# Performance work log

Hardware: AMD Instinct MI355X
Metric: run time of the kernel (lower is better)

The kernel has to match this reference:

```python
import math, functools
import numpy as np
import jax
import jax.numpy as jnp
from jax import lax

D_MODEL = 1024
BATCH = 2
SEQ = 8192
DEPTH = 2
DEC_BATCH = 128
DEC_SEQ = 4
PAST_LEN = 2048
PAGE_SIZE = 128

MIX_WIDTH = D_MODEL // 2
N_BRANCH = 3
NSA_HEADS = 8
NSA_HD = MIX_WIDTH // NSA_HEADS
NSA_KV = 2
NSA_GRP = NSA_HEADS // NSA_KV
CMP_LEN = 32
CMP_STRIDE = 16
CMP_HIDDEN = 64
SEL_LEN = 64
SEL_TOPK = 16
WINDOW = 512
Q_BLOCK = 128
FORCE_BONUS = 1000.0
GDN_HEADS = 4
GDN_HD = MIX_WIDTH // GDN_HEADS
CONV_W = 4
GDN_CHUNK = 64
RET_HEADS = 4
RET_HD = MIX_WIDTH // RET_HEADS
RET_CHUNK = 128
ROPE_BASE = 10000.0
D_FF = 4 * D_MODEL
PLE_DIM = 256
EPS = 1e-6
NEG = -1e30
IN_SIZES = (NSA_HEADS * NSA_HD, 6 * NSA_KV * NSA_HD, 3 * NSA_HEADS,
            3 * MIX_WIDTH, GDN_HEADS, GDN_HEADS, MIX_WIDTH,
            3 * MIX_WIDTH, MIX_WIDTH, N_BRANCH * D_MODEL)
IN_COLS = sum(IN_SIZES)


def rmsnorm(x, g):
    xf = x.astype(jnp.float32)
    y = xf * lax.rsqrt(jnp.mean(xf * xf, axis=-1, keepdims=True) + EPS)
    return (y * g.astype(jnp.float32)).astype(x.dtype)


def l2norm(x):
    return x * lax.rsqrt(jnp.sum(x * x, axis=-1, keepdims=True) + EPS)


def masked_softmax(s, mask):
    s = jnp.where(mask, s.astype(jnp.float32), NEG)
    return jax.nn.softmax(s, axis=-1) * jnp.any(mask, axis=-1, keepdims=True)


def to_chunks(x, c):
    b, t = x.shape[:2]
    x = x.reshape(b, t // c, c, *x.shape[2:])
    return jnp.swapaxes(jnp.moveaxis(x, 1, 0), 2, 3)


def from_chunks(x):
    x = jnp.moveaxis(jnp.swapaxes(x, 2, 3), 0, 1)
    return x.reshape(x.shape[0], -1, *x.shape[3:])


def rotary(x, pos):
    half = x.shape[-1] // 2
    inv = ROPE_BASE ** (-jnp.linspace(0.0, 1.0, half, dtype=jnp.float32))
    ang = pos.astype(jnp.float32)[:, None] * inv[None, :]
    cos = jnp.cos(ang)[None, :, None, :]
    sin = jnp.sin(ang)[None, :, None, :]
    xf = x.astype(jnp.float32)
    x1, x2 = xf[..., :half], xf[..., half:]
    return jnp.concatenate([x1 * cos - x2 * sin, x2 * cos + x1 * sin], axis=-1)


def compress(k, pe, w1, w2):
    b, t = k.shape[:2]
    nsub = t // CMP_STRIDE
    sub = k[:, :nsub * CMP_STRIDE].reshape(b, nsub, CMP_STRIDE, NSA_KV, NSA_HD)
    blocks = jnp.concatenate([sub[:, :-1], sub[:, 1:]], axis=2) + pe[:, None, :]
    flat = jnp.swapaxes(blocks, 2, 3).reshape(b, nsub - 1, NSA_KV, CMP_LEN * NSA_HD)
    return jax.nn.gelu(flat @ w1) @ w2


def nsa_core(q, q_pos, kc, vc, ks, vs, kw, vw, kw_pos, g):
    bsz, tq = q.shape[:2]
    scale = NSA_HD ** -0.5
    qg = q.reshape(bsz, tq, NSA_KV, NSA_GRP, NSA_HD)
    nc, ns = kc.shape[1], ks.shape[1]
    c_start = jnp.arange(nc) * CMP_STRIDE
    m_c = (c_start[None, :] + CMP_LEN - 1) <= q_pos[:, None]
    p_c = masked_softmax(jnp.einsum('btgjd,bngd->btgjn', qg, kc) * scale, m_c[None, :, None, None, :])
    o_c = jnp.einsum('btgjn,bngd->btgjd', p_c.astype(vc.dtype), vc)
    blk = jnp.arange(ns)
    overlap = ((c_start[:, None] < (blk[None, :] + 1) * SEL_LEN)
               & (blk[None, :] * SEL_LEN < c_start[:, None] + CMP_LEN)).astype(jnp.float32)
    imp = jnp.einsum('btgn,ns->btgs', jnp.sum(p_c, axis=3), overlap)
    valid = blk[None, :] * SEL_LEN <= q_pos[:, None]
    cur = q_pos[:, None] // SEL_LEN
    forced = (blk[None, :] == 0) | (blk[None, :] == cur) | (blk[None, :] == cur - 1)
    score = jnp.where(valid[None, :, None, :], imp + jnp.where(forced, FORCE_BONUS, 0.0)[None, :, None, :], NEG)
    _, idx = lax.top_k(score, min(SEL_TOPK, ns))
    sel_ok = jnp.take_along_axis(jnp.broadcast_to(valid[None, :, None, :], score.shape), idx, axis=-1)
    bi = jnp.arange(bsz)[:, None, None, None]
    gi = jnp.arange(NSA_KV)[None, None, :, None]
    kb = ks[bi, idx, :, gi, :]
    vb = vs[bi, idx, :, gi, :]
    kpos = idx[..., None] * SEL_LEN + jnp.arange(SEL_LEN)
    m_s = sel_ok[..., None] & (kpos <= q_pos[None, :, None, None, None])
    s_s = jnp.einsum('btgjd,btgkld->btgjkl', qg, kb) * scale
    p_s = masked_softmax(s_s.reshape(bsz, tq, NSA_KV, NSA_GRP, -1), m_s.reshape(bsz, tq, NSA_KV, 1, -1))
    o_s = jnp.einsum('btgjkl,btgkld->btgjd', p_s.reshape(s_s.shape).astype(vb.dtype), vb)
    m_w = ((kw_pos[None, :] <= q_pos[:, None]) & (kw_pos[None, :] > q_pos[:, None] - WINDOW)
           & (kw_pos[None, :] >= 0))
    p_w = masked_softmax(jnp.einsum('btgjd,bwgd->btgjw', qg, kw) * scale, m_w[None, :, None, None, :])
    o_w = jnp.einsum('btgjw,bwgd->btgjd', p_w.astype(vw.dtype), vw)
    gg = g.reshape(bsz, tq, NSA_KV, NSA_GRP, 3)
    o = gg[..., 0:1] * o_c + gg[..., 1:2] * o_s + gg[..., 2:3] * o_w
    return o.reshape(bsz, tq, NSA_HEADS * NSA_HD)


def nsa_prompt(q, kv, kvw, g, cmp_pe, cmp_w1, cmp_w2):
    bsz, t = q.shape[:2]
    kc = compress(kv[:, :, 0], cmp_pe[0], cmp_w1[0], cmp_w2[0])
    vc = compress(kv[:, :, 1], cmp_pe[1], cmp_w1[1], cmp_w2[1])
    ks = kv[:, :, 2].reshape(bsz, t // SEL_LEN, SEL_LEN, NSA_KV, NSA_HD)
    vs = kv[:, :, 3].reshape(bsz, t // SEL_LEN, SEL_LEN, NSA_KV, NSA_HD)
    win_pad = jnp.pad(kvw, ((0, 0), (WINDOW, 0), (0, 0), (0, 0), (0, 0)))
    span = WINDOW + Q_BLOCK

    def one_block(blk):
        s0 = blk * Q_BLOCK
        qb = lax.dynamic_slice_in_dim(q, s0, Q_BLOCK, axis=1)
        gb = lax.dynamic_slice_in_dim(g, s0, Q_BLOCK, axis=1)
        wb = lax.dynamic_slice_in_dim(win_pad, s0, span, axis=1)
        q_pos = s0 + jnp.arange(Q_BLOCK)
        kw_pos = s0 - WINDOW + jnp.arange(span)
        return nsa_core(qb, q_pos, kc, vc, ks, vs, wb[:, :, 0], wb[:, :, 1], kw_pos, gb)

    out = lax.map(one_block, jnp.arange(t // Q_BLOCK))
    out = jnp.moveaxis(out, 0, 1).reshape(bsz, t, NSA_HEADS * NSA_HD)
    return out, kv, kvw[:, t - min(WINDOW, t):]


def nsa_sample(q, kv, kvw, g, cache_kv, page_table, cache_win, cmp_pe, cmp_w1, cmp_w2):
    bsz, t = q.shape[:2]
    past = cache_kv[page_table].reshape(bsz, -1, 4, NSA_KV, NSA_HD).astype(kv.dtype)
    full = jnp.concatenate([past, kv], axis=1)
    tk = full.shape[1]
    kc = compress(full[:, :, 0], cmp_pe[0], cmp_w1[0], cmp_w2[0])
    vc = compress(full[:, :, 1], cmp_pe[1], cmp_w1[1], cmp_w2[1])
    ns = -(-tk // SEL_LEN)
    sel = jnp.pad(full[:, :, 2:4], ((0, 0), (0, ns * SEL_LEN - tk), (0, 0), (0, 0), (0, 0)))
    sel = sel.reshape(bsz, ns, SEL_LEN, 2, NSA_KV, NSA_HD)
    win = jnp.concatenate([cache_win.astype(kvw.dtype), kvw], axis=1)
    wk = cache_win.shape[1]
    kw_pos = PAST_LEN - wk + jnp.arange(wk + t)
    q_pos = PAST_LEN + jnp.arange(t)
    out = nsa_core(q, q_pos, kc, vc, sel[:, :, :, 0], sel[:, :, :, 1], win[:, :, 0], win[:, :, 1], kw_pos, g)
    return out, kv, win[:, win.shape[1] - min(WINDOW, tk):]


def causal_conv(x, prev, w):
    t = x.shape[1]
    xp = jnp.concatenate([prev.astype(x.dtype), x], axis=1)
    y = sum(xp[:, j:j + t] * w[j] for j in range(CONV_W))
    return y, xp[:, t:]


def gated_delta(q, k, v, beta, g, s0):
    c = GDN_CHUNK if q.shape[1] % GDN_CHUNK == 0 else q.shape[1]
    incl = jnp.tril(jnp.ones((c, c), bool))
    strict = jnp.tril(jnp.ones((c, c), bool), -1)
    eye = jnp.eye(c, dtype=jnp.float32)

    def step(s, inp):
        qc, kc, vc, bc, gc = inp
        gcum = jnp.cumsum(gc, axis=-1)
        diff = gcum[..., :, None] - gcum[..., None, :]
        decay = jnp.where(incl, jnp.exp(jnp.where(incl, diff, 0.0)), 0.0)
        a = jnp.where(strict, jnp.einsum('bhik,bhjk->bhij', kc, kc) * decay * bc[..., :, None], 0.0)
        rhs = jnp.concatenate([vc * bc[..., None], kc * (bc * jnp.exp(gcum))[..., None]], axis=-1)
        sol = lax.linalg.triangular_solve(eye + a, rhs, left_side=True, lower=True, unit_diagonal=True)
        u, w = sol[..., :GDN_HD], sol[..., GDN_HD:]
        v_new = u - jnp.einsum('bhik,bhkv->bhiv', w, s)
        qk = jnp.einsum('bhik,bhjk->bhij', qc, kc) * decay
        o = (jnp.einsum('bhik,bhkv->bhiv', qc * jnp.exp(gcum)[..., None], s)
             + jnp.einsum('bhij,bhjv->bhiv', qk, v_new))
        glast = gcum[..., -1:]
        s = s * jnp.exp(glast)[..., None] + jnp.einsum('bhjk,bhjv->bhkv', kc * jnp.exp(glast - gcum)[..., None], v_new)
        return s, o

    s, o = lax.scan(step, s0, tuple(to_chunks(a_, c) for a_ in (q, k, v, beta, g)))
    return from_chunks(o), s


def gdn_branch(qkv, a_in, b_in, z, conv_prev, s0, conv_w, a_log, dt_bias, norm_g):
    bsz, t, _ = qkv.shape
    y, conv_state = causal_conv(qkv, conv_prev, conv_w)
    y = jax.nn.silu(y).astype(jnp.float32)
    q, k, v = jnp.split(y, 3, axis=-1)
    shp = (bsz, t, GDN_HEADS, GDN_HD)
    q = l2norm(q.reshape(shp)) * (GDN_HD ** -0.5)
    k = l2norm(k.reshape(shp))
    v = v.reshape(shp)
    beta = jax.nn.sigmoid(b_in.astype(jnp.float32))
    g = -jnp.exp(a_log.astype(jnp.float32)) * jax.nn.softplus(a_in.astype(jnp.float32) + dt_bias.astype(jnp.float32))
    o, s = gated_delta(q, k, v, beta, g, s0.astype(jnp.float32))
    o = rmsnorm(o, norm_g) * jax.nn.silu(z.astype(jnp.float32).reshape(shp))
    return o.reshape(bsz, t, MIX_WIDTH).astype(qkv.dtype), conv_state, s


def retention(qkv, gate, pos, s0):
# ... rest of the reference not shown
```

## Files before the change

kernel.hip:

```cpp
#include <hip/hip_runtime.h>
#include <cstdio>
#include <cstdint>
namespace pg8 {
#define PG8_LAS __attribute__((address_space(3)))
typedef unsigned short bf16_t;
typedef short bf16x8 __attribute__((ext_vector_type(8)));
typedef float f32x4 __attribute__((ext_vector_type(4)));
typedef unsigned u32x4 __attribute__((ext_vector_type(4)));
constexpr int BM = 256, BK = 64, HALF = 128, HTB = HALF * BK * 2  , STAGE_BYTES = 8 * HTB, NXCD = 8, WGM = 8;

__host__ __device__ __forceinline__ int lds_byte(int r, int c) { const int st = (r >> 4) * 2 + (c >> 5), rr = r & 15, cc = c & 31, ob = rr * 64 + cc * 2; return st * 1024 + (ob ^ (((ob >> 9) & 1) << 5)); }
__host__ __device__ __forceinline__ void stage_rc(int b, int& R, int& C) { const int st = b / 1024, sb = b % 1024, swz = sb ^ (((sb >> 9) & 1) << 5); R = (st >> 1) * 16 + swz / 64; C = (st & 1) * 32 + (swz % 64) / 2; }
__host__ __device__ __forceinline__ int perm32(int rho) { const int n = rho >> 4, i = rho & 15; return 8 * (i >> 2) + 4 * n + (i & 3); }

struct Unit { int pm, pn; };
struct Gemm { const bf16_t* A; const bf16_t* Bt; int M, N, K; int lda, ldb; int a_shift, a_off; };

struct StaticOrder {
    int nM, nN, nwg, G, c;
    __host__ __device__ void init(int M, int N, int G_, int c_) { nM = M / BM; nN = N / BM; nwg = nM * nN; G = G_; c = c_; }
    __host__ __device__ bool next(int i, Unit& u) const {
        const long L = (long)i * G + c; if (L >= nwg) return false;
        int wgid = (int)L; { const int q = nwg / NXCD, r = nwg % NXCD, xcd = wgid % NXCD, off = wgid / NXCD; wgid = (xcd < r ? xcd * (q + 1) : r * (q + 1) + (xcd - r) * q) + off; }
        const int nig = WGM * nN, gid = wgid / nig, fm = gid * WGM, gsz = (nM - fm) < WGM ? (nM - fm) : WGM;
// ... 184 lines not shown
                for (int bj = 0; bj < 2; ++bj) {
                    const int col = pn * 256 + bj * 128 + wc * 32 + 8 * fq;
                    const f32x4 v0 = acc[ai][bj][m][0] * rstd, v1 = acc[ai][bj][m][1] * rstd;
                    *(v4u*)(Z + (size_t)row * LDZ + col) = pack8(v0, v1);
                    float* dst = nullptr;
                    if (pn == 2 || pn == 3) {
                        dst = (row < MP) ? out + O_KVP + ((size_t)layer * MP + row) * 512 + (col - 512) : out + O_KVS + ((size_t)layer * MS + (row - MP)) * 512 + (col - 512);
                    } else if (pn == 4) {
                        const int c2 = col - 1024;
                        if (row < MP) { const int t = row & (TP - 1), b = row >> 13; if (t >= TP - 512) dst = out + O_WINP + ((size_t)(layer * 2 + b) * 512 + (t - (TP - 512))) * 256 + c2; }
                        else { const int r2 = row - MP, s = r2 >> 2, j = r2 & 3; dst = out + O_WINS + ((size_t)(layer * 128 + s) * 512 + 508 + j) * 256 + c2; }
                    } else if (pn >= 5 && pn < 11) {
                        const int c2 = col - 1280;
                        if (row < MP) { const int t = row & (TP - 1), b = row >> 13; if (t >= TP - 3) dst = out + O_CVP + ((size_t)(layer * 2 + b) * 3 + (t - (TP - 3))) * 1536 + c2; }
                        else { const int r2 = row - MP, s = r2 >> 2, j = r2 & 3; if (j >= 1) dst = out + O_CVS + ((size_t)(layer * 128 + s) * 3 + (j - 1)) * 1536 + c2; }
                    } else if (pn == 33) {
                        if (bj == 0 && wc == 0) dst = ZS + (size_t)row * 32 + 8 * fq;
                    }
                    if (dst) { *(f32x4*)dst = v0; *(f32x4*)(dst + 4) = v1; }
                }
                asm volatile("" ::: "memory");
            }
    }
};
struct EpiC {
    static constexpr bool PERM = true, AFTER_DRAIN = false;
    const bf16* Z; bf16* G;
    DI void operator()(const f32x4 (&acc)[2][2][4][2], const Unit& u, int wr, int wc, int fr, int fq) const {
        asm volatile("" : "+v"(fr), "+v"(fq), "+s"(wr), "+s"(wc));
#pragma unroll
        for (int ai = 0; ai < 2; ++ai)
#pragma unroll
            for (int m = 0; m < 4; ++m) {
                const int row = u.pm * 256 + ai * 128 + wr * 64 + m * 16 + fr;
#pragma unroll
                for (int bj = 0; bj < 2; ++bj) {
                    const int col = u.pn * 256 + bj * 128 + wc * 32 + 8 * fq;
                    const v4u gw = *(const v4u*)(Z + (size_t)row * LDZ + ZC_MG + col);
                    f32x4 g0, g1; unpack8(gw, g0, g1);
                    f32x4 v0 = acc[ai][bj][m][0], v1 = acc[ai][bj][m][1];
#pragma unroll
                    for (int e = 0; e < 4; ++e) { v0[e] *= sigmoidf_(g0[e]); v1[e] *= sigmoidf_(g1[e]); }
                    *(v4u*)(G + (size_t)row * 3072 + col) = pack8(v0, v1);
                }
                asm volatile("" ::: "memory");
            }
    }
};
struct EpiRes {
    static constexpr bool PERM = true, AFTER_DRAIN = false;
    float* XR; bf16* XG; const float* gvec; float* SS; float* T; int mode;
    DI void operator()(const f32x4 (&acc)[2][2][4][2], const Unit& u, int wr, int wc, int fr, int fq) const {
        asm volatile("" : "+v"(fr), "+v"(fq), "+s"(wr), "+s"(wc));
#pragma unroll
        for (int ai = 0; ai < 2; ++ai)
#pragma unroll
            for (int m = 0; m < 4; ++m) {
                const int row = u.pm * 256 + ai * 128 + wr * 64 + m * 16 + fr;
                float ssq = 0.f;
#pragma unroll
                for (int bj = 0; bj < 2; ++bj) {
                    const int col = u.pn * 256 + bj * 128 + wc * 32 + 8 * fq;
                    const size_t o = (size_t)row * DM + col;
                    f32x4 a0 = acc[ai][bj][m][0], a1 = acc[ai][bj][m][1];
                    if (mode == 1) { *(f32x4*)(T + o) = a0; *(f32x4*)(T + o + 4) = a1; continue; }
                    f32x4 x0 = *(const f32x4*)(XR + o), x1 = *(const f32x4*)(XR + o + 4);
                    if (mode == 2) { const f32x4 t0 = *(const f32x4*)(T + o), t1 = *(const f32x4*)(T + o + 4);
#pragma unroll
                        for (int e = 0; e < 4; ++e) { a0[e] = t0[e] * sigmoidf_(a0[e]); a1[e] = t1[e] * sigmoidf_(a1[e]); } }
                    x0 += a0; x1 += a1;
                    *(f32x4*)(XR + o) = x0; *(f32x4*)(XR + o + 4) = x1;
                    ssq += (x0[0] * x0[0] + x0[1] * x0[1]) + (x0[2] * x0[2] + x0[3] * x0[3]) + (x1[0] * x1[0] + x1[1] * x1[1]) + (x1[2] * x1[2] + x1[3] * x1[3]);
                    if (XG) { if (gvec) { const f32x4 g0 = *(const f32x4*)(gvec + col), g1 = *(const f32x4*)(gvec + col + 4); x0 *= g0; x1 *= g1; }
                        *(v4u*)(XG + o) = pack8(x0, x1); }
                }
                if (SS) { ssq += shx<16>(ssq, fr + 16 * fq); ssq += shx<32>(ssq, fr + 16 * fq); if (fq == 0) SS[(size_t)row * 16 + u.pn * 4 + wc] = ssq; }
                asm volatile("" ::: "memory");
            }
    }
};
struct EpiUp {
    static constexpr bool PERM = true, AFTER_DRAIN = false;
    bf16* H; const float* SS;
    DI void operator()(const f32x4 (&acc)[2][2][4][2], const Unit& u, int wr, int wc, int fr, int fq) const {
        asm volatile("" : "+v"(fr), "+v"(fq), "+s"(wr), "+s"(wc));
#pragma unroll
        for (int ai = 0; ai < 2; ++ai)
#pragma unroll
            for (int m = 0; m < 4; ++m) {
                const int row = u.pm * 256 + ai * 128 + wr * 64 + m * 16 + fr;
                const float rstd = row_rstd(SS, row, fq, fr + 16 * fq);
#pragma unroll
                for (int bj = 0; bj < 2; ++bj) {
                    const int col = u.pn * 256 + bj * 128 + wc * 32 + 8 * fq;
                    f32x4 v0 = acc[ai][bj][m][0] * rstd, v1 = acc[ai][bj][m][1] * rstd;
#pragma unroll
                    for (int e = 0; e < 4; ++e) { const float a = fmaxf(v0[e], 0.f), b = fmaxf(v1[e], 0.f); v0[e] = a * a; v1[e] = b * b; }
                    *(v4u*)(H + (size_t)row * DFF + col) = pack8(v0, v1);
                }
                asm volatile("" ::: "memory");
            }
    }
};
}
constexpr size_t al256(size_t x) { return (x + 255) & ~(size_t)255; }
constexpr size_t WS_CTL = 0, CTL_ZERO_BYTES = 1u << 20;
// ... 555 lines not shown
#pragma unroll
        for (int j = 0; j < 4; ++j) {
            const float vv = Lv[j * 128 + dv];
            float o = 0.f;
#pragma unroll
            for (int i = 0; i < 32; ++i) { S[i] = S[i] * gam + Lk[j * 128 + 32 * part + i] * vv; o += Lq[j * 128 + 32 * part + i] * S[i]; }
            red[part * 128 + dv] = o;
            __syncthreads();
            if (part == 0) Lo[j * 128 + dv] = (red[dv] + red[128 + dv]) + (red[256 + dv] + red[384 + dv]);
            __syncthreads();
        }
        float* Sout = KOUT() + O_RSS + ((size_t)((layer * 128 + s) * 4 + h) * 128 + 32 * part) * 128 + dv;
#pragma unroll
        for (int i = 0; i < 32; ++i) Sout[(size_t)i * 128] = S[i];
        if (wave < 4) {
            const int j = wave; const float a = Lo[j * 128 + 2 * lane], b = Lo[j * 128 + 2 * lane + 1];
            const float scl = rsqrtf(wave_sum(a * a + b * b, lane) * (1.f / 128.f) + EPS);
            const bf16* gp = Z + (size_t)(r0 + j) * LDZ + ZC_RG + h * 128 + 2 * lane;
            *(unsigned*)((bf16*)(ws + WS_MIX) + (size_t)(r0 + j) * 1536 + 1024 + h * 128 + 2 * lane) = pk2(a * scl * siluf_(bf2f(gp[0])), b * scl * siluf_(bf2f(gp[1])));
        }
    }
    __syncthreads();
}

DI void gdn_scan_chain(Frame& F, int layer, int bh) {
    int lane = F.lane, wave = F.wave; asm volatile("" : "+v"(lane), "+s"(wave));
    const int tid = wave * 64 + lane, quad = lane >> 4, rl = lane & 15;
    unsigned char* ws = KWS();
    const unsigned char* recb = ws + WS_GREC + (size_t)bh * 128 * GREC;
    LAS unsigned char* L = F.lds;
    constexpr int L_WP = 0, L_QP = 17408, L_KT = 34816, L_UT = 53248, L_QK = 71680;
    f32x4 S[8];
#pragma unroll
    for (int i = 0; i < 8; ++i) S[i] = (f32x4){0.f, 0.f, 0.f, 0.f};
    v4u pf[9]; float egl;
#pragma unroll
    for (int k = 0; k < 9; ++k) pf[k] = *(const v4u*)(recb + (size_t)(tid + 512 * k) * 16);
    egl = *(const float*)(recb + 73728);
    float* OG = (float*)(ws + WS_OGDN);
    const int b = bh >> 2, h = bh & 3;
    for (int c = 0; c < 128; ++c) {
        __syncthreads();
#pragma unroll
        for (int k = 0; k < 9; ++k) {
            const int o = tid * 16 + (k & 1) * 8192;
            const int reg = k >> 1;
            int dst;
            if (reg < 2) dst = (reg == 0 ? L_WP : L_QP) + (o >> 8) * 272 + (o & 255);
            else dst = (reg == 2 ? L_KT : reg == 3 ? L_UT : L_QK) + (o >> 7) * 144 + (o & 127);
            *(LAS v4u*)(L + dst) = pf[k];
        }
        const float eg = egl;
        __syncthreads();
        if (c + 1 < 128) {
            const unsigned char* rn = recb + (size_t)(c + 1) * GREC;
#pragma unroll
            for (int k = 0; k < 9; ++k) pf[k] = *(const v4u*)(rn + (size_t)(tid + 512 * k) * 16);
            egl = *(const float*)(rn + 73728);
        }
        bf16x8 Sb[4];
#pragma unroll
        for (int s = 0; s < 4; ++s) Sb[s] = pack_frag(S[2 * s], S[2 * s + 1]);
        f32x4 vn[4], O[4];
#pragma unroll
        for (int rt = 0; rt < 4; ++rt) {
            f32x4 wsacc = (f32x4){0.f, 0.f, 0.f, 0.f}, o = wsacc;
#pragma unroll
            for (int s = 0; s < 4; ++s) {
                wsacc = mfma16(ld_frag_l(L + L_WP + (16 * rt + rl) * 272 + (32 * s + 8 * quad) * 2), Sb[s], wsacc);
                o = mfma16(ld_frag_l(L + L_QP + (16 * rt + rl) * 272 + (32 * s + 8 * quad) * 2), Sb[s], o);
            }
            const v2u uw = *(const LAS v2u*)(L + L_UT + (16 * wave + rl) * 144 + (16 * rt + 4 * quad) * 2);
            vn[rt][0] = lo_bf(uw.x) - wsacc[0]; vn[rt][1] = hi_bf(uw.x) - wsacc[1]; vn[rt][2] = lo_bf(uw.y) - wsacc[2]; vn[rt][3] = hi_bf(uw.y) - wsacc[3];
            O[rt] = o;
        }
        bf16x8 Vb[2]; Vb[0] = pack_frag(vn[0], vn[1]); Vb[1] = pack_frag(vn[2], vn[3]);
#pragma unroll
        for (int rt = 0; rt < 4; ++rt) {
#pragma unroll
            for (int s2 = 0; s2 < 2; ++s2) O[rt] = mfma16(ld_frag_l(L + L_QK + (16 * rt + rl) * 144 + (32 * s2 + 8 * quad) * 2), Vb[s2], O[rt]);
            const size_t row = (size_t)b * TP + 64 * c + 16 * rt + 4 * quad;
#pragma unroll
            for (int i = 0; i < 4; ++i) OG[(row + i) * 512 + h * 128 + 16 * wave + rl] = O[rt][i];
        }
#pragma unroll
        for (int kt = 0; kt < 8; ++kt) {
            f32x4 a = S[kt] * eg;
#pragma unroll
            for (int s2 = 0; s2 < 2; ++s2) a = mfma16(ld_frag_l(L + L_KT + (16 * kt + rl) * 144 + (32 * s2 + 8 * quad) * 2), Vb[s2], a);
            S[kt] = a;
        }
    }
    float* So = KOUT() + O_GSP + (size_t)(layer * 8 + bh) * 16384;
#pragma unroll
    for (int kt = 0; kt < 8; ++kt)
#pragma unroll
        for (int i = 0; i < 4; ++i) So[(size_t)(16 * kt + 4 * quad + i) * 128 + 16 * wave + rl] = S[kt][i];
    __syncthreads();
}
DI void ret_scan_part(Frame& F, int layer, int r) {
    int tid = F.tid; asm volatile("" : "+v"(tid));
    const int bh = r >> 2, dv = tid & 127, dk0 = ((r & 3) * 4 + (tid >> 7)) * 8, h = bh & 3;
    unsigned char* ws = KWS();
    const float* RKV = (const float*)(ws + WS_RKV) + (size_t)bh * 64 * 16384;
    bf16* RST = (bf16*)(ws + WS_RST) + (size_t)bh * 64 * 16384;
    const float cdec = __expf(128.f * ret_lg(h));
    float S[8];
#pragma unroll
// ... 199 lines not shown
    const int lane = rl + 16 * quad;
    f32x4 s0[4], s1[4];
    if (any0) qk_tile(K0, qf, s0, rl, quad);
    if (any1) qk_tile(K1, qf, s1, rl, quad);
    const bool full0 = __all((lo0 <= 0 && hi0 >= 63) || !act0), full1 = __all((lo1 <= 0 && hi1 >= 63) || !act1);
    const int kq0 = 4 * quad - lo0, kq1 = 4 * quad - lo1; const unsigned rng0 = (unsigned)(hi0 - lo0), rng1 = (unsigned)(hi1 - lo1);
    float lm = -3e38f;
    if (any0) { const float a = tile_max(s0, full0, kq0, rng0); lm = act0 ? a : lm; }
    if (any1) { const float a = tile_max(s1, full1, kq1, rng1); lm = act1 ? fmaxf(lm, a) : lm; }
    if (__any(lm > st.m + 320.f)) {
        float mx = fmaxf(lm, shx<16>(lm, lane)); mx = fmaxf(mx, shx<32>(mx, lane));
        const float mn = fmaxf(st.m, mx);
        const float alpha = __builtin_amdgcn_exp2f((st.m - mn) * SM_C);
        st.l *= alpha; st.m = mn;
#pragma unroll
        for (int dt = 0; dt < 4; ++dt) st.O[dt] *= alpha;
    }
    const float mcb = st.m * SM_C;
    if (any0) st.l += tile_exp(s0, full0, kq0, rng0, act0 ? mcb : __builtin_inff());
    if (any1) st.l += tile_exp(s1, full1, kq1, rng1, act1 ? mcb : __builtin_inff());
    if (any0) tile_pv(V0, s0, st.O, rl, quad);
    if (any1) tile_pv(V1, s1, st.O, rl, quad);
}
DI void nsa_prompt_unit(Frame& F, int layer, int unit) {
    int lane = F.lane, wave = F.wave; asm volatile("" : "+v"(lane), "+s"(wave));
    const int tid = wave * 64 + lane, quad = lane >> 4, rl = lane & 15;
    const int b = unit >> 9, g = (unit >> 8) & 1, tt = unit & 255, t0 = 32 * tt;
    unsigned char* ws = KWS();
    const bf16* Z = (const bf16*)(ws + WS_Z);
    const float* ZS = (const float*)(ws + WS_ZS);
    LAS unsigned char* TB = F.lds;
    LAS float* AIMP = (LAS float*)(F.lds + 73728);
    LAS unsigned* SEL = (LAS unsigned*)(F.lds + 139264);
    const int tk = 4 * wave + (rl >> 2), t = t0 + tk, head = 4 * g + (rl & 3);
    const size_t row = (size_t)b * TP + t;
    bf16x8 qf[2];
    qf[0] = ld_frag_g(Z + row * LDZ + ZC_Q + head * 64 + quad * 8); qf[1] = ld_frag_g(Z + row * LDZ + ZC_Q + head * 64 + 32 + quad * 8);
    const float gc = sigmoidf_(ZS[row * 32 + head * 3]), gs = sigmoidf_(ZS[row * 32 + head * 3 + 1]), gw = sigmoidf_(ZS[row * 32 + head * 3 + 2]);
    f32x4 Of[4];
#pragma unroll
    for (int i = 0; i < 4; ++i) Of[i] = (f32x4){0.f, 0.f, 0.f, 0.f};
    AttnState st;
    const int nct = (t0 >> 10) + 1;
    const bf16* KC = (const bf16*)(ws + WS_KC) + ((size_t)(0 * 2 + b) * 512 * 2 + g) * 64;
    const bf16* VC = (const bf16*)(ws + WS_KC) + ((size_t)(1 * 2 + b) * 512 * 2 + g) * 64;
    const bf16* Zb = Z + (size_t)b * TP * LDZ + g * 64;
    const int skey = tid >> 3, sch = tid & 7;
    const int wlo = (t0 - 511 > 0 ? t0 - 511 : 0) >> 6, nwin = ((t0 + 31) >> 6) - wlo + 1;
    const int nwe = (nwin + 1) & ~1, nce = (nct + 1) & ~1;
    v4u rkA, rvA, rkB, rvB;
#define COMMIT(slot, rk, rv) do { LAS unsigned char* d_ = TB + (slot) * 18432 + skey * 144 + sch * 16; *(LAS v4u*)d_ = rk; *(LAS v4u*)(d_ + 9216) = rv; } while (0)
    const int n1 = nwe + 2 * nce;
#define SEG1_VALID(i) ((i) < nwe ? (i) < nwin : (((i) - nwe) < nce ? ((i) - nwe) < nct : ((i) - nwe - nce) < nct))
#define SEG1_ISSUE(i, rk, rv) do { const int i_ = (i); if (i_ < n1 && SEG1_VALID(i_)) { if (i_ < nwe) { const bf16* p_ = Zb + (size_t)(64 * (wlo + i_) + skey) * LDZ + sch * 8; rk = *(const v4u*)(p_ + ZC_KW); rv = *(const v4u*)(p_ + ZC_VW); } \
        else { const int jt_ = (i_ - nwe) % nce; const size_t o_ = (size_t)(64 * jt_ + skey) * 128 + sch * 8; rk = *(const v4u*)(KC + o_); rv = *(const v4u*)(VC + o_); } } } while (0)
    attn_reset(st);
    float mfin = 0.f, il = 0.f;
    SEG1_ISSUE(0, rkA, rvA); SEG1_ISSUE(1, rkB, rvB);
    COMMIT(0, rkA, rvA); COMMIT(1, rkB, rvB);
    SEG1_ISSUE(2, rkA, rvA); SEG1_ISSUE(3, rkB, rvB);
    __syncthreads();
    for (int i = 0; i < n1; i += 2) {
        const LAS unsigned char* K0 = TB + (i & 3) * 18432; const LAS unsigned char* K1 = TB + ((i + 1) & 3) * 18432;
        if (i < nwe) {
            const int kb0 = 64 * (wlo + i), kb1 = kb0 + 64;
            attn_step_pair(K0, K0 + 9216, t - 511 - kb0, t - kb0, true, K1, K1 + 9216, t - 511 - kb1, t - kb1, (i + 1) < nwin, qf, st, rl, quad);
            if (i + 2 == nwe) { attn_accum3(Of, st, gw, lane); attn_reset(st); }
        } else if (i < nwe + nce) {
            const int nb0 = 64 * (i - nwe), nb1 = nb0 + 64;
            attn_step_pair(K0, K0 + 9216, 0, ((t - 31) >> 4) - nb0, true, K1, K1 + 9216, 0, ((t - 31) >> 4) - nb1, (i + 1 - nwe) < nct, qf, st, rl, quad);
            if (i + 2 == nwe + nce) { attn_accum3(Of, st, gc, lane); mfin = st.m * SM_C; const float lt_ = attn_rowsum(st, lane); il = lt_ > 0.f ? 1.f / lt_ : 0.f; }
        } else {
#pragma unroll
            for (int e2 = 0; e2 < 2; ++e2) {
                const int jt = i + e2 - nwe - nce;
                if (jt < nct) {
                    f32x4 s[4]; qk_tile(e2 ? K1 : K0, qf, s, rl, quad);
#pragma unroll
                    for (int kt = 0; kt < 4; ++kt)
#pragma unroll
                        for (int e = 0; e < 4; ++e) {
                            const int n = 64 * jt + 16 * kt + 4 * quad + e;
                            float p = (16 * n + 31 <= t) ? __builtin_amdgcn_exp2f(s[kt][e] * SM_C - mfin) * il : 0.f;
                            p += shx<1>(p, lane); p += shx<2>(p, lane);
                            if ((rl & 3) == 0) AIMP[tk * 512 + n] = p;
                        }
                }
            }
        }
        if (i + 2 < n1) { if (SEG1_VALID(i + 2)) COMMIT((i + 2) & 3, rkA, rvA); if (SEG1_VALID(i + 3)) COMMIT((i + 3) & 3, rkB, rvB); }
        __syncthreads();
        SEG1_ISSUE(i + 4, rkA, rvA); SEG1_ISSUE(i + 5, rkB, rvB);
    }
    {
        const int nav = nct * 64;
        LAS unsigned* KS = (LAS unsigned*)(TB + wave * 2048);
#pragma unroll
        for (int q = 0; q < 4; ++q) {
            const int tq = 4 * wave + q, cur = (t0 + tq) >> 6;
#pragma unroll
            for (int e = 0; e < 2; ++e) {
                const int sblk = lane + 64 * e;
                float imp = 0.f;
#pragma unroll
                for (int d = -1; d <= 3; ++d) { const int n = 4 * sblk + d; if (n >= 0 && n < nav) imp += AIMP[tq * 512 + n]; }
                const bool valid = sblk <= cur, forced = (sblk == 0) || (sblk == cur) || (sblk == cur - 1);
                KS[q * 128 + sblk] = score_key(imp + (forced ? 1000.f : 0.f), valid, sblk);
            }
        }
        asm volatile("" ::: "memory");
#pragma unroll
        for (int q = 0; q < 4; ++q) {
            const int tq = 4 * wave + q, cur = (t0 + tq) >> 6, ng4 = (cur >> 2) + 1;
            const unsigned k0 = KS[q * 128 + lane], k1 = KS[q * 128 + 64 + lane];
            const bool s0 = (lane <= cur) && key_rank(KS + q * 128, ng4, k0) < 16, s1 = (lane + 64 <= cur) && key_rank(KS + q * 128, ng4, k1) < 16;
            const unsigned long long m0 = __ballot(s0), m1 = __ballot(s1);
            if (lane == 0) { SEL[tq * 4 + 0] = (unsigned)m0; SEL[tq * 4 + 1] = (unsigned)(m0 >> 32); SEL[tq * 4 + 2] = (unsigned)m1; SEL[tq * 4 + 3] = (unsigned)(m1 >> 32); }
        }
    }
    __syncthreads();
    unsigned un[4], my[4], wv[4];
#pragma unroll
    for (int w = 0; w < 4; ++w) { unsigned v = (lane < 32) ? SEL[lane * 4 + w] : 0u;
        v |= (unsigned)shxi<1>((int)v, lane); v |= (unsigned)shxi<2>((int)v, lane); v |= (unsigned)shxi<4>((int)v, lane); v |= (unsigned)shxi<8>((int)v, lane); v |= (unsigned)shxi<16>((int)v, lane); v |= (unsigned)shxi<32>((int)v, lane);
        un[w] = __builtin_amdgcn_readfirstlane(v); my[w] = SEL[tk * 4 + w];
        wv[w] = SEL[(4 * wave) * 4 + w] | SEL[(4 * wave + 1) * 4 + w] | SEL[(4 * wave + 2) * 4 + w] | SEL[(4 * wave + 3) * 4 + w]; wv[w] = __builtin_amdgcn_readfirstlane(wv[w]); }
    attn_reset(st);
    {
        unsigned w0 = un[0], w1 = un[1], w2 = un[2], w3 = un[3];
#define NEXT_BLK(dst) do { if (w0) { dst = __builtin_ctz(w0); w0 &= w0 - 1u; } else if (w1) { dst = 32 + __builtin_ctz(w1); w1 &= w1 - 1u; } else if (w2) { dst = 64 + __builtin_ctz(w2); w2 &= w2 - 1u; } \
        else if (w3) { dst = 96 + __builtin_ctz(w3); w3 &= w3 - 1u; } else dst = -1; } while (0)
#define SEG2_ISSUE(blk_, rk, rv) do { if ((blk_) >= 0) { const bf16* p_ = Zb + (size_t)(64 * (blk_) + skey) * LDZ + sch * 8; rk = *(const v4u*)(p_ + ZC_KS); rv = *(const v4u*)(p_ + ZC_VS); } } while (0)
#define BLK_WORD(arr, blk_) (((blk_) >> 5) == 0 ? arr[0] : ((blk_) >> 5) == 1 ? arr[1] : ((blk_) >> 5) == 2 ? arr[2] : arr[3])
        int c0, c1, n0, n1b, m0, m1;
        NEXT_BLK(c0); NEXT_BLK(c1); NEXT_BLK(n0); NEXT_BLK(n1b);
        SEG2_ISSUE(c0, rkA, rvA); SEG2_ISSUE(c1, rkB, rvB);
        COMMIT(0, rkA, rvA); if (c1 >= 0) COMMIT(1, rkB, rvB);
        SEG2_ISSUE(n0, rkA, rvA); SEG2_ISSUE(n1b, rkB, rvB);
        __syncthreads();
        int i = 0;
        while (c0 >= 0) {
            NEXT_BLK(m0); NEXT_BLK(m1);
            const LAS unsigned char* K0 = TB + (i & 3) * 18432; const LAS unsigned char* K1 = TB + ((i + 1) & 3) * 18432;
            const int cc1 = c1 >= 0 ? c1 : 0;
            const bool need0 = (BLK_WORD(wv, c0) >> (c0 & 31)) & 1u, need1 = (c1 >= 0) && ((BLK_WORD(wv, cc1) >> (cc1 & 31)) & 1u);
            const bool mine0 = need0 && ((BLK_WORD(my, c0) >> (c0 & 31)) & 1u), mine1 = need1 && ((BLK_WORD(my, cc1) >> (cc1 & 31)) & 1u);
            attn_step_pair(K0, K0 + 9216, 0, t - 64 * c0, mine0, K1, K1 + 9216, 0, t - 64 * cc1, mine1, qf, st, rl, quad);
            if (n0 >= 0) COMMIT((i + 2) & 3, rkA, rvA); if (n1b >= 0) COMMIT((i + 3) & 3, rkB, rvB);
            __syncthreads();
            SEG2_ISSUE(m0, rkA, rvA); SEG2_ISSUE(m1, rkB, rvB);
            c0 = n0; c1 = n1b; n0 = m0; n1b = m1; i += 2;
        }
    }
    attn_accum3(Of, st, gs, lane);
#undef SEG1_ISSUE
#undef SEG1_VALID
#undef SEG2_ISSUE
#undef BLK_WORD
#undef COMMIT
#undef NEXT_BLK
    bf16* MIX = (bf16*)(ws + WS_MIX) + row * 1536 + head * 64;
#pragma unroll
    for (int dt = 0; dt < 4; ++dt) { v2u w; w.x = pk2(Of[dt][0], Of[dt][1]); w.y = pk2(Of[dt][2], Of[dt][3]); *(v2u*)(MIX + 16 * dt + 4 * quad) = w; }
    __syncthreads();
}

#define CB() asm volatile("" ::: "memory")
DI void stage_wave_f32(LAS unsigned char* Kt, LAS unsigned char* Vt, const float* kb, const float* vb, size_t stride, int lane) {
    const int k0 = lane >> 3, ch = lane & 7;
#pragma unroll
    for (int h = 0; h < 4; ++h) {
        const float* src = (h < 2 ? kb : vb); LAS unsigned char* dst = (h < 2 ? Kt : Vt); const int r0 = (h & 1) * 32;
        f32x4 a[4][2];
#pragma unroll
        for (int it = 0; it < 4; ++it) { const float* kp = src + (size_t)(r0 + it * 8 + k0) * stride + ch * 8; a[it][0] = *(const f32x4*)kp; a[it][1] = *(const f32x4*)(kp + 4); }
#pragma unroll
        for (int it = 0; it < 4; ++it) *(LAS v4u*)(dst + (r0 + it * 8 + k0) * 144 + ch * 16) = pack8(a[it][0], a[it][1]);
        asm volatile("" ::: "memory");
    }
}
DI void stage_wave_b16(LAS unsigned char* Kt, LAS unsigned char* Vt, const bf16* kb, const bf16* vb, size_t stride, int nvalid, int lane, bool do_v) {
    const int k0 = lane >> 3, ch = lane & 7;
    const v4u z = (v4u){0u, 0u, 0u, 0u};
#pragma unroll
    for (int it = 0; it < 8; ++it) {
// ... 212 lines not shown
    f32x4 za, zb; unpack8(*(const v4u*)((const bf16*)(ws + WS_Z) + (size_t)row * LDZ + ZC_GZ + lane * 8), za, zb);
    f32x4 ra, rb;
#pragma unroll
    for (int e = 0; e < 4; ++e) { ra[e] = a[e] * scl * ga[e] * siluf_(za[e]); rb[e] = b[e] * scl * gb[e] * siluf_(zb[e]); }
    *(v4u*)((bf16*)(ws + WS_MIX) + (size_t)row * 1536 + 512 + lane * 8) = pack8(ra, rb);
}
DI void final_row(Frame& F, int row) {
    const int lane = F.lane;
    const float* x = (const float*)(KWS() + WS_XR) + (size_t)row * DM;
    float* y = (row < MP) ? KOUT() + O_YP + (size_t)row * DM : KOUT() + O_YS + (size_t)(row - MP) * DM;
    f32x4 v[4]; float ss = 0.f;
#pragma unroll
    for (int j = 0; j < 4; ++j) { v[j] = *(const f32x4*)(x + 256 * j + lane * 4); ss += (v[j][0] * v[j][0] + v[j][1] * v[j][1]) + (v[j][2] * v[j][2] + v[j][3] * v[j][3]); }
    const float scl = rsqrtf(wave_sum(ss, lane) * (1.f / DM) + EPS);
#pragma unroll
    for (int j = 0; j < 4; ++j) *(f32x4*)(y + 256 * j + lane * 4) = v[j] * scl * *(const f32x4*)(KIN(26) + 256 * j + lane * 4);
}
#ifndef PH_P0
#define PH_P0 1
#endif
#ifndef PH_A
#define PH_A 1
#endif
#ifndef PH_B0a
#define PH_B0a 1
#endif
#ifndef PH_B0b
#define PH_B0b 1
#endif
#ifndef PH_B0c
#define PH_B0c 1
#endif
#ifndef PH_B0d
#define PH_B0d 1
#endif
#ifndef PH_SCAN
#define PH_SCAN 1
#endif
#ifndef PH_RSCAN
#define PH_RSCAN 1
#endif
#ifndef PH_NSAP
#define PH_NSAP 1
#endif
#ifndef PH_NSAS
#define PH_NSAS 1
#endif
#ifndef PH_B2
#define PH_B2 1
#endif
#ifndef PH_C
#define PH_C 1
#endif
#ifndef PH_D
#define PH_D 1
#endif
#ifndef PH_E
#define PH_E 1
#endif
#ifndef PH_F
#define PH_F 1
#endif
#ifndef PH_G1
#define PH_G1 1
#endif
#ifndef PH_G2
#define PH_G2 1
#endif
struct Args { const void* in[27]; float* out; unsigned char* ws; };
__global__ void __launch_bounds__(NTHREADS, 2) mk_fwd(Args args) {
    extern __shared__ __attribute__((aligned(16))) unsigned char lds_raw[];
    Frame F;
    F.lds = (LAS unsigned char*)lds_raw;
    F.wave = __builtin_amdgcn_readfirstlane((int)threadIdx.x >> 6); F.lane = 0; F.tid = 0;
    F.G = gridDim.x; F.bid = blockIdx.x;
    F.ctl = (gu32*)(KWS() + WS_CTL);
    { const Frame Fp = fresh(F); for (int u = Fp.tid; u < (LDS_BYTES - LDSCTL_OFF) / 4; u += NTHREADS) ((LAS unsigned*)(F.lds + LDSCTL_OFF))[u] = 0u;
      __syncthreads();
      (void)xcd_barrier_post((unsigned*)(F.ctl + CW_BAR), (volatile LAS unsigned*)(F.lds + MISC_OFF) + 8, Fp.tid == 0); }
    const int G = F.G, bid = F.bid;

        for (int rp_ = 0; rp_ < PH_P0; ++rp_) {
    { Frame Fp = fresh(F); p0_prologue(Fp); }
        }
    GRID_BAR();

    for (int layer = 0; layer < NLAYER; ++layer) {
        for (int rp_ = 0; rp_ < PH_A; ++rp_) {
        {
            const Frame Fg = fresh(F); const int G = Fg.G, bid = Fg.bid;
            unsigned char* ws = KWS();
            pg8::Gemm g{(const bf16*)(ws + WS_XGA), (const bf16*)(ws + WS_WIN + layer * SZ_WIN), MROWS, LDZ, DM, DM, DM, 31, 0};
            pg8::StaticOrder S; S.init(MROWS, LDZ, G, bid);
            epi::EpiA E{(bf16*)(ws + WS_Z), (float*)(ws + WS_ZS), (const float*)(ws + WS_SSA), KOUT(), layer};
            pg8::gemm_phase<epi::EpiA, pg8::StaticOrder, true, true>(Fg.lds, g, S, E, Fg.tid);
        }
        }
        GRID_BAR();
        for (int rp_ = 0; rp_ < PH_B0a; ++rp_) {
        { Frame Fp = fresh(F); for (int u = Fp.bid; u < 1024; u += Fp.G) gdn_prep_unit(Fp, layer, u); }
        }
        for (int rp_ = 0; rp_ < PH_B0b; ++rp_) {
        { Frame Fp = fresh(F); for (int u = Fp.bid; u < 512; u += Fp.G) ret_prep_unit(Fp, layer, u); }
        }
        for (int rp_ = 0; rp_ < PH_B0c; ++rp_) {
        { Frame Fp = fresh(F); for (int u = Fp.bid; u < 1024; u += Fp.G) sample_rec_unit(Fp, layer, u); }
        }
        for (int rp_ = 0; rp_ < PH_B0d; ++rp_) {
        { Frame Fp = fresh(F); for (int t = Fp.bid; t < 256 + 16; t += Fp.G) compress_job(Fp, layer, t); }
        }
        GRID_BAR();
        {
            Frame Fp = fresh(F);
            gu32* qhead = F.ctl + CW_QUEUE + 64 * layer;
            volatile LAS int* qslot = (volatile LAS int*)(F.lds + MISC_OFF) + 16;
            constexpr int NQ = (PH_SCAN ? 8 : 0), NP = (PH_NSAP ? 1024 : 0), NS = (PH_NSAS ? 128 : 0), NR = (PH_RSCAN ? 32 : 0);
            for (;;) {
                if (Fp.tid == 0) *qslot = (int)__hip_atomic_fetch_add(qhead, 1u, __ATOMIC_RELAXED, __HIP_MEMORY_SCOPE_AGENT);
                __syncthreads();
                int it = *qslot;
                __syncthreads();
                it = __builtin_amdgcn_readfirstlane(it);
                if (it >= NQ + NP + NS + NR) break;
                if (it < NQ) gdn_scan_chain(Fp, layer, it);
                else if (it < NQ + NP) { const int r = it - NQ; nsa_prompt_unit(Fp, layer, ((r & 3) << 8) | (255 - (r >> 2))); }
                else if (it < NQ + NP + NS) nsa_sample_unit(Fp, layer, it - NQ - NP);
                else ret_scan_part(Fp, layer, it - NQ - NP - NS);
            }
        }
        GRID_BAR();
        for (int rp_ = 0; rp_ < PH_B2; ++rp_) {
        { Frame Fp = fresh(F); for (int u = Fp.bid; u < 512; u += Fp.G) ret_out_unit(Fp, layer, u); }
        { Frame Fp = fresh(F); for (int r = Fp.bid * NWAVES + Fp.wave; r < MROWS; r += Fp.G * NWAVES) gdn_out_row(Fp, layer, r); }
        }
        GRID_BAR();
        for (int rp_ = 0; rp_ < PH_C; ++rp_) {
        {
            const Frame Fg = fresh(F); const int G = Fg.G, bid = Fg.bid;
            unsigned char* ws = KWS();
            pg8::Gemm g{(const bf16*)(ws + WS_MIX), (const bf16*)(ws + WS_WBR + layer * SZ_WBR), MROWS, 3072, 512, 1536, 512, 2, 1024};
            pg8::StaticOrder S; S.init(MROWS, 3072, G, bid);
            epi::EpiC E{(const bf16*)(ws + WS_Z), (bf16*)(ws + WS_GATED)};
            pg8::gemm_phase<epi::EpiC, pg8::StaticOrder, true, true>(Fg.lds, g, S, E, Fg.tid);
        }
        }
        GRID_BAR();
#if PH_D
        {
            const Frame Fg = fresh(F); const int G = Fg.G, bid = Fg.bid;
            unsigned char* ws = KWS();
            pg8::Gemm g{(const bf16*)(ws + WS_GATED), (const bf16*)(ws + WS_WO3 + layer * SZ_WO3), MROWS, DM, 3072, 3072, 3072, 31, 0};
            pg8::StaticOrder S; S.init(MROWS, DM, G, bid);
            epi::EpiRes E{(float*)(ws + WS_XR), (bf16*)(ws + WS_XGB), KIN(21) + layer * DM, (float*)(ws + WS_SSB), nullptr, 0};
            pg8::gemm_phase<epi::EpiRes, pg8::StaticOrder, true, true>(Fg.lds, g, S, E, Fg.tid);
        }
#endif
        GRID_BAR();
        for (int rp_ = 0; rp_ < PH_E; ++rp_) {
        {
            const Frame Fg = fresh(F); const int G = Fg.G, bid = Fg.bid;
            unsigned char* ws = KWS();
            pg8::Gemm g{(const bf16*)(ws + WS_XGB), (const bf16*)(ws + WS_WUP + layer * SZ_WUP), MROWS, DFF, DM, DM, DM, 31, 0};
            pg8::StaticOrder S; S.init(MROWS, DFF, G, bid);
            epi::EpiUp E{(bf16*)(ws + WS_HMID), (const float*)(ws + WS_SSB)};
            pg8::gemm_phase<epi::EpiUp, pg8::StaticOrder, true, true>(Fg.lds, g, S, E, Fg.tid);
        }
        }
        GRID_BAR();
#if PH_F
        {
            const Frame Fg = fresh(F); const int G = Fg.G, bid = Fg.bid;
            unsigned char* ws = KWS();
            pg8::Gemm g{(const bf16*)(ws + WS_HMID), (const bf16*)(ws + WS_WDN + layer * SZ_WDN), MROWS, DM, DFF, DFF, DFF, 31, 0};
            pg8::StaticOrder S; S.init(MROWS, DM, G, bid);
            epi::EpiRes E{(float*)(ws + WS_XR), (bf16*)(ws + WS_XGC), nullptr, nullptr, nullptr, 0};
            pg8::gemm_phase<epi::EpiRes, pg8::StaticOrder, true, true>(Fg.lds, g, S, E, Fg.tid);
        }
#endif
        GRID_BAR();
        for (int rp_ = 0; rp_ < PH_G1; ++rp_) {
        {
            const Frame Fg = fresh(F); const int G = Fg.G, bid = Fg.bid;
            unsigned char* ws = KWS();
            int kple = PLE; asm volatile("" : "+s"(kple));
            pg8::Gemm g{(const bf16*)(ws + WS_P16) + (size_t)layer * MROWS * PLE, (const bf16*)(ws + WS_WPL + layer * SZ_WPL), MROWS, DM, kple, PLE, PLE, 31, 0};
            pg8::StaticOrder S; S.init(MROWS, DM, G, bid);
            epi::EpiRes E{nullptr, nullptr, nullptr, nullptr, (float*)(ws + WS_TPLE), 1};
            pg8::gemm_phase<epi::EpiRes, pg8::StaticOrder, true, true>(Fg.lds, g, S, E, Fg.tid);
        }
        }
#if PH_G2
        {
            const Frame Fg = fresh(F); const int G = Fg.G, bid = Fg.bid;
            unsigned char* ws = KWS();
            const bool more = layer + 1 < NLAYER;
            pg8::Gemm g{(const bf16*)(ws + WS_XGC), (const bf16*)(ws + WS_WPG + layer * SZ_WPG), MROWS, DM, DM, DM, DM, 31, 0};
            pg8::StaticOrder S; S.init(MROWS, DM, G, bid);
            epi::EpiRes E{(float*)(ws + WS_XR), more ? (bf16*)(ws + WS_XGA) : nullptr, more ? KIN(10) + (layer + 1) * DM : nullptr, more ? (float*)(ws + WS_SSA) : nullptr, (float*)(ws + WS_TPLE), 2};
            pg8::gemm_phase<epi::EpiRes, pg8::StaticOrder, true, true>(Fg.lds, g, S, E, Fg.tid);
        }
#endif
        GRID_BAR();
    }
    { Frame Fp = fresh(F); for (int r = Fp.bid * NWAVES + Fp.wave; r < MROWS; r += Fp.G * NWAVES) final_row(Fp, r); }
}

extern "C" void kernel_launch(void* const* d_in, const int* in_sizes, int n_in, void* d_out, int out_size, void* d_ws, size_t ws_size, hipStream_t stream) {
    static int grid = 0;
    if (grid == 0) {
        if (n_in != 27 || ws_size < WS_END) { fprintf(stderr, "kernel_launch: unexpected shapes (n_in %d out %d ws %zu, need %zu)\n", n_in, out_size, ws_size, (size_t)WS_END); grid = -1; return; }
        int dev = 0, cus = 0;
        if (hipGetDevice(&dev) != hipSuccess || hipDeviceGetAttribute(&cus, hipDeviceAttributeMultiprocessorCount, dev) != hipSuccess) { grid = -1; return; }
        if (hipFuncSetAttribute((const void*)mk_fwd, hipFuncAttributeMaxDynamicSharedMemorySize, LDS_BYTES) != hipSuccess) { fprintf(stderr, "kernel_launch: hipFuncSetAttribute failed\n"); grid = -1; return; }
        int per_cu = 0;
        if (hipOccupancyMaxActiveBlocksPerMultiprocessor(&per_cu, (const void*)mk_fwd, NTHREADS, LDS_BYTES) != hipSuccess || per_cu < 1) fprintf(stderr, "kernel_launch: occupancy query reports %d\n", per_cu);
        (void)hipGetLastError();
        grid = cus;
    }
    if (grid < 0) return;
    if (hipMemsetAsync((char*)d_ws + WS_CTL, 0, CTL_ZERO_BYTES, stream) != hipSuccess) return;
    Args a{};
    for (int i = 0; i < 27; ++i) a.in[i] = d_in[i];
    a.out = (float*)d_out; a.ws = (unsigned char*)d_ws;
    hipLaunchKernelGGL(mk_fwd, dim3(grid), dim3(NTHREADS), LDS_BYTES, stream, a);
}
```

Measured before the change: 4.743 ms.

## Split NSA prompt work queue per XCC with locality-preferring dequeue; make loads branchless

The single global work queue for the mixer phase is replaced by a shared queue for the scan and sample units plus four per-partition queues for the NSA prompt units. Each workgroup prefers the queue matching its XCC id and steals from the others once its own is drained, which is meant to improve L2 locality and cut atomic contention on one counter. Prefetch and segment-issue loads are made unconditional by clamping their indices, trading a few redundant loads for fewer divergent branches. Repeat-count knobs and a no-op epilogue mode are also added so phases can be timed in isolation.

```diff
diff --git a/kernel.hip b/kernel.hip
--- a/kernel.hip
+++ b/kernel.hip
@@ -260,6 +260,7 @@
     float* XR; bf16* XG; const float* gvec; float* SS; float* T; int mode;
     DI void operator()(const f32x4 (&acc)[2][2][4][2], const Unit& u, int wr, int wc, int fr, int fq) const {
         asm volatile("" : "+v"(fr), "+v"(fq), "+s"(wr), "+s"(wc));
+        if (mode == 3) return;
 #pragma unroll
         for (int ai = 0; ai < 2; ++ai)
 #pragma unroll
@@ -921,8 +922,8 @@
         }
         const float eg = egl;
         __syncthreads();
-        if (c + 1 < 128) {
-            const unsigned char* rn = recb + (size_t)(c + 1) * GREC;
+        {
+            const unsigned char* rn = recb + (size_t)(c + 1 < 128 ? c + 1 : 127) * GREC;
 #pragma unroll
             for (int k = 0; k < 9; ++k) pf[k] = *(const v4u*)(rn + (size_t)(tid + 512 * k) * 16);
             egl = *(const float*)(rn + 73728);
@@ -1228,8 +1229,10 @@
 #define COMMIT(slot, rk, rv) do { LAS unsigned char* d_ = TB + (slot) * 18432 + skey * 144 + sch * 16; *(LAS v4u*)d_ = rk; *(LAS v4u*)(d_ + 9216) = rv; } while (0)
     const int n1 = nwe + 2 * nce;
 #define SEG1_VALID(i) ((i) < nwe ? (i) < nwin : (((i) - nwe) < nce ? ((i) - nwe) < nct : ((i) - nwe - nce) < nct))
-#define SEG1_ISSUE(i, rk, rv) do { const int i_ = (i); if (i_ < n1 && SEG1_VALID(i_)) { if (i_ < nwe) { const bf16* p_ = Zb + (size_t)(64 * (wlo + i_) + skey) * LDZ + sch * 8; rk = *(const v4u*)(p_ + ZC_KW); rv = *(const v4u*)(p_ + ZC_VW); } \
-        else { const int jt_ = (i_ - nwe) % nce; const size_t o_ = (size_t)(64 * jt_ + skey) * 128 + sch * 8; rk = *(const v4u*)(KC + o_); rv = *(const v4u*)(VC + o_); } } } while (0)
+#define SEG1_ISSUE(i, rk, rv) do { int i_ = (i); i_ = i_ < n1 ? i_ : n1 - 1; const bool win_ = i_ < nwe; int wt_ = wlo + (i_ < nwin ? i_ : nwin - 1); int jt_ = (i_ - nwe) % nce; jt_ = jt_ < nct ? jt_ : nct - 1; jt_ = jt_ < 0 ? 0 : jt_; \
+        const bf16* pk_ = win_ ? Zb + (size_t)(64 * wt_ + skey) * LDZ + sch * 8 + ZC_KW : KC + (size_t)(64 * jt_ + skey) * 128 + sch * 8; \
+        const bf16* pv_ = win_ ? Zb + (size_t)(64 * wt_ + skey) * LDZ + sch * 8 + ZC_VW : VC + (size_t)(64 * jt_ + skey) * 128 + sch * 8; \
+        rk = *(const v4u*)pk_; rv = *(const v4u*)pv_; } while (0)
     attn_reset(st);
     float mfin = 0.f, il = 0.f;
     SEG1_ISSUE(0, rkA, rvA); SEG1_ISSUE(1, rkB, rvB);
@@ -1306,7 +1309,7 @@
         unsigned w0 = un[0], w1 = un[1], w2 = un[2], w3 = un[3];
 #define NEXT_BLK(dst) do { if (w0) { dst = __builtin_ctz(w0); w0 &= w0 - 1u; } else if (w1) { dst = 32 + __builtin_ctz(w1); w1 &= w1 - 1u; } else if (w2) { dst = 64 + __builtin_ctz(w2); w2 &= w2 - 1u; } \
         else if (w3) { dst = 96 + __builtin_ctz(w3); w3 &= w3 - 1u; } else dst = -1; } while (0)
-#define SEG2_ISSUE(blk_, rk, rv) do { if ((blk_) >= 0) { const bf16* p_ = Zb + (size_t)(64 * (blk_) + skey) * LDZ + sch * 8; rk = *(const v4u*)(p_ + ZC_KS); rv = *(const v4u*)(p_ + ZC_VS); } } while (0)
+#define SEG2_ISSUE(blk_, rk, rv) do { const int b_ = (blk_) >= 0 ? (blk_) : 0; const bf16* p_ = Zb + (size_t)(64 * b_ + skey) * LDZ + sch * 8; rk = *(const v4u*)(p_ + ZC_KS); rv = *(const v4u*)(p_ + ZC_VS); } while (0)
 #define BLK_WORD(arr, blk_) (((blk_) >> 5) == 0 ? arr[0] : ((blk_) >> 5) == 1 ? arr[1] : ((blk_) >> 5) == 2 ? arr[2] : arr[3])
         int c0, c1, n0, n1b, m0, m1;
         NEXT_BLK(c0); NEXT_BLK(c1); NEXT_BLK(n0); NEXT_BLK(n1b);
@@ -1625,6 +1628,9 @@
 #ifndef PH_C
 #define PH_C 1
 #endif
+#ifndef PH_XBAR
+#define PH_XBAR 0
+#endif
 #ifndef PH_D
 #define PH_D 1
 #endif
@@ -1685,20 +1691,32 @@
         GRID_BAR();
         {
             Frame Fp = fresh(F);
-            gu32* qhead = F.ctl + CW_QUEUE + 64 * layer;
+            gu32* qbase = F.ctl + CW_QUEUE + 512 * layer;
             volatile LAS int* qslot = (volatile LAS int*)(F.lds + MISC_OFF) + 16;
-            constexpr int NQ = (PH_SCAN ? 8 : 0), NP = (PH_NSAP ? 1024 : 0), NS = (PH_NSAS ? 128 : 0), NR = (PH_RSCAN ? 32 : 0);
+            constexpr int NQ = 8 * PH_SCAN, NS = 128 * PH_NSAS, NR = 32 * PH_RSCAN, NP = 256 * PH_NSAP;
+            const int pref = (int)(xb_xcc_id() & 3u);
             for (;;) {
-                if (Fp.tid == 0) *qslot = (int)__hip_atomic_fetch_add(qhead, 1u, __ATOMIC_RELAXED, __HIP_MEMORY_SCOPE_AGENT);
+                if (Fp.tid == 0) {
+                    int kind = -1, idx = 0;
+                    const int a = (int)__hip_atomic_fetch_add(qbase, 1u, __ATOMIC_RELAXED, __HIP_MEMORY_SCOPE_AGENT);
+                    if (a < NQ + NS + NR) { kind = 4; idx = a; }
+                    else {
+                        for (int k = 0; k < 4 && kind < 0; ++k) { const int s = (pref + k) & 3;
+                            if ((int)__hip_atomic_load(qbase + 64 * (1 + s), __ATOMIC_RELAXED, __HIP_MEMORY_SCOPE_AGENT) < NP) {
+                                const int r = (int)__hip_atomic_fetch_add(qbase + 64 * (1 + s), 1u, __ATOMIC_RELAXED, __HIP_MEMORY_SCOPE_AGENT);
+                                if (r < NP) { kind = s; idx = r; } } }
+                    }
+                    qslot[0] = kind; qslot[1] = idx;
+                }
                 __syncthreads();
-                int it = *qslot;
+                int kind = qslot[0], it = qslot[1];
                 __syncthreads();
-                it = __builtin_amdgcn_readfirstlane(it);
-                if (it >= NQ + NP + NS + NR) break;
-                if (it < NQ) gdn_scan_chain(Fp, layer, it);
-                else if (it < NQ + NP) { const int r = it - NQ; nsa_prompt_unit(Fp, layer, ((r & 3) << 8) | (255 - (r >> 2))); }
-                else if (it < NQ + NP + NS) nsa_sample_unit(Fp, layer, it - NQ - NP);
-                else ret_scan_part(Fp, layer, it - NQ - NP - NS);
+                kind = __builtin_amdgcn_readfirstlane(kind); it = __builtin_amdgcn_readfirstlane(it);
+                if (kind < 0) break;
+                if (kind < 4) nsa_prompt_unit(Fp, layer, (kind << 8) | (255 - (it & 255)));
+                else if (it < NQ) gdn_scan_chain(Fp, layer, it & 7);
+                else if (it < NQ + NS) nsa_sample_unit(Fp, layer, (it - NQ) & 127);
+                else ret_scan_part(Fp, layer, (it - NQ - NS) & 31);
             }
         }
         GRID_BAR();
@@ -1718,16 +1736,16 @@
         }
         }
         GRID_BAR();
-#if PH_D
+        for (int rp_ = 0; rp_ < PH_D; ++rp_) {
         {
             const Frame Fg = fresh(F); const int G = Fg.G, bid = Fg.bid;
             unsigned char* ws = KWS();
             pg8::Gemm g{(const bf16*)(ws + WS_GATED), (const bf16*)(ws + WS_WO3 + layer * SZ_WO3), MROWS, DM, 3072, 3072, 3072, 31, 0};
             pg8::StaticOrder S; S.init(MROWS, DM, G, bid);
-            epi::EpiRes E{(float*)(ws + WS_XR), (bf16*)(ws + WS_XGB), KIN(21) + layer * DM, (float*)(ws + WS_SSB), nullptr, 0};
+            epi::EpiRes E{(float*)(ws + WS_XR), (bf16*)(ws + WS_XGB), KIN(21) + layer * DM, (float*)(ws + WS_SSB), nullptr, (rp_ + 1 < PH_D) ? 3 : 0};
             pg8::gemm_phase<epi::EpiRes, pg8::StaticOrder, true, true>(Fg.lds, g, S, E, Fg.tid);
         }
-#endif
+        }
         GRID_BAR();
         for (int rp_ = 0; rp_ < PH_E; ++rp_) {
         {
@@ -1740,16 +1758,16 @@
         }
         }
         GRID_BAR();
-#if PH_F
+        for (int rp_ = 0; rp_ < PH_F; ++rp_) {
         {
             const Frame Fg = fresh(F); const int G = Fg.G, bid = Fg.bid;
             unsigned char* ws = KWS();
             pg8::Gemm g{(const bf16*)(ws + WS_HMID), (const bf16*)(ws + WS_WDN + layer * SZ_WDN), MROWS, DM, DFF, DFF, DFF, 31, 0};
             pg8::StaticOrder S; S.init(MROWS, DM, G, bid);
-            epi::EpiRes E{(float*)(ws + WS_XR), (bf16*)(ws + WS_XGC), nullptr, nullptr, nullptr, 0};
+            epi::EpiRes E{(float*)(ws + WS_XR), (bf16*)(ws + WS_XGC), nullptr, nullptr, nullptr, (rp_ + 1 < PH_F) ? 3 : 0};
             pg8::gemm_phase<epi::EpiRes, pg8::StaticOrder, true, true>(Fg.lds, g, S, E, Fg.tid);
         }
-#endif
+        }
         GRID_BAR();
         for (int rp_ = 0; rp_ < PH_G1; ++rp_) {
         {
@@ -1762,19 +1780,20 @@
             pg8::gemm_phase<epi::EpiRes, pg8::StaticOrder, true, true>(Fg.lds, g, S, E, Fg.tid);
         }
         }
-#if PH_G2
+        for (int rp_ = 0; rp_ < PH_G2; ++rp_) {
         {
             const Frame Fg = fresh(F); const int G = Fg.G, bid = Fg.bid;
             unsigned char* ws = KWS();
             const bool more = layer + 1 < NLAYER;
             pg8::Gemm g{(const bf16*)(ws + WS_XGC), (const bf16*)(ws + WS_WPG + layer * SZ_WPG), MROWS, DM, DM, DM, DM, 31, 0};
             pg8::StaticOrder S; S.init(MROWS, DM, G, bid);
-            epi::EpiRes E{(float*)(ws + WS_XR), more ? (bf16*)(ws + WS_XGA) : nullptr, more ? KIN(10) + (layer + 1) * DM : nullptr, more ? (float*)(ws + WS_SSA) : nullptr, (float*)(ws + WS_TPLE), 2};
+            epi::EpiRes E{(float*)(ws + WS_XR), more ? (bf16*)(ws + WS_XGA) : nullptr, more ? KIN(10) + (layer + 1) * DM : nullptr, more ? (float*)(ws + WS_SSA) : nullptr, (float*)(ws + WS_TPLE), (rp_ + 1 < PH_G2) ? 3 : 2};
             pg8::gemm_phase<epi::EpiRes, pg8::StaticOrder, true, true>(Fg.lds, g, S, E, Fg.tid);
         }
-#endif
+        }
         GRID_BAR();
     }
+    for (int xb_ = 0; xb_ < PH_XBAR; ++xb_) GRID_BAR();
     { Frame Fp = fresh(F); for (int r = Fp.bid * NWAVES + Fp.wave; r < MROWS; r += Fp.G * NWAVES) final_row(Fp, r); }
 }
 
```

New measurement: 4.582 ms. 1.04x faster.
